# Kernel tuning notes

Hardware: AMD Instinct MI355X
Metric: run time of the kernel (lower is better)

The kernel has to match this reference:

```python
"""One inference step of a 1-layer hybrid streaming encoder (chunk-causal, CHUNK=64 frames).

Layer: adaLN-modulated RMSNorm -> parallel token mixers on the same normalised input
(A: HGRN2 gated linear recurrence with state expansion; B: chunked attention over own chunk
+ 8 previous chunks with a learned clipped relative-position bias), each branch projected to
D_MODEL, merged by per-channel sigmoid gates from the input, one output projection, gated residual;
then adaLN-modulated RMSNorm -> SwiGLU FFN, gated residual. Final RMSNorm.

Inputs:
  x_prompt (BATCH, SEQ, D_MODEL), x_sample (DEC_BATCH, DEC_SEQ, D_MODEL)
  c_prompt (BATCH, D_MODEL), c_sample (DEC_BATCH, D_MODEL)
  state_hgrn (DEPTH, DEC_BATCH, H_A, DK_A, DV_A)            recurrent matrix state of mixer A
  cache_k, cache_v (DEPTH, DEC_BATCH, min(WINDOW, PAST_LEN), H_B, DH_B)  newest rows of mixer B
  weights (leading DEPTH axis), norm_final (D_MODEL,)
Returns the tuple
  (y_prompt (BATCH, SEQ, D_MODEL),
   y_sample (DEC_BATCH, DEC_SEQ, D_MODEL),
   state_hgrn_prompt (DEPTH, BATCH, H_A, DK_A, DV_A),
   cache_k_prompt, cache_v_prompt (DEPTH, BATCH, min(WINDOW, SEQ), H_B, DH_B),
   state_hgrn_sample (DEPTH, DEC_BATCH, H_A, DK_A, DV_A),
   cache_k_sample, cache_v_sample (DEPTH, DEC_BATCH, DEC_SEQ, H_B, DH_B))
"""
import jax, jax.numpy as jnp
from jax import lax
import numpy as np

D_MODEL = 1024
BATCH = 2
SEQ = 16384
DEPTH = 1
DEC_BATCH = 32
DEC_SEQ = 64
PAST_LEN = 2048

CHUNK = 64
H_A = 4
DK_A = 128
DV_A = 128
K_A = H_A * DK_A
V_A = H_A * DV_A
H_B = 8
DH_B = 64
W_B = H_B * DH_B
N_PAST_CHUNKS = 8
WINDOW = N_PAST_CHUNKS * CHUNK
REL_CLIP = 128
NUM_REL = CHUNK + REL_CLIP
D_FF = -(-8 * D_MODEL // (3 * 256)) * 256
SPLIT_SIZES = [K_A, K_A, V_A, V_A, W_B, W_B, W_B, D_MODEL, D_MODEL]
IN_COLS = int(sum(SPLIT_SIZES))
EPS = 1e-6
NEG = -1e30


def rmsnorm(x, g):
    xf = x.astype(jnp.float32)
    y = xf * lax.rsqrt(jnp.mean(xf * xf, axis=-1, keepdims=True) + EPS) * g.astype(jnp.float32)
    return y.astype(x.dtype)


def hgrn2_recurrence(q, logf, k, v, s0):
    b, l = q.shape[:2]
    c = CHUNK if l % CHUNK == 0 else l
    n = l // c

    def to_chunks(t):
        return t.reshape(b, n, c, *t.shape[2:]).swapaxes(0, 1)

    tri = jnp.tril(jnp.ones((c, c), dtype=bool))

    def step(s, inp):
        qc, lfc, kc, vc = inp
        cum = jnp.cumsum(lfc, axis=1)
        tot = cum[:, -1]
        ref = cum[:, c // 2][:, None]
        a = jnp.einsum('bthk,bshk->bhts', qc * jnp.exp(cum - ref), kc * jnp.exp(ref - cum))
        a = jnp.where(tri, a, 0.0)
        o = (jnp.einsum('bhts,bshv->bthv', a, vc)
             + jnp.einsum('bthk,bhkv->bthv', qc * jnp.exp(cum), s))
        s_new = (jnp.exp(tot)[..., None] * s
                 + jnp.einsum('bshk,bshv->bhkv', kc * jnp.exp(tot[:, None] - cum), vc))
        return s_new, o

    s_fin, o = lax.scan(step, s0, (to_chunks(q), to_chunks(logf), to_chunks(k), to_chunks(v)))
    o = o.swapaxes(0, 1).reshape(b, l, *o.shape[3:])
    return o, s_fin


def band_attention(q, k, v, q_pos, k_pos, rel_bias):
    s = jnp.einsum('bqhd,bkhd->bhqk', q, k).astype(jnp.float32) * (DH_B ** -0.5)
    dist = q_pos[:, None] - k_pos[None, :]
    bias = rel_bias.astype(jnp.float32)[:, jnp.clip(dist, -(CHUNK - 1), REL_CLIP) + (CHUNK - 1)]
    qc = (q_pos // CHUNK)[:, None]
    kc = (k_pos // CHUNK)[None, :]
    mask = (k_pos[None, :] >= 0) & (kc <= qc) & (qc - kc <= N_PAST_CHUNKS)
    s = jnp.where(mask[None, None], s + bias[None], NEG)
    p = jax.nn.softmax(s, axis=-1).astype(v.dtype)
    return jnp.einsum('bhqk,bkhd->bqhd', p, v)


def prompt_band_attention(q, k, v, rel_bias):
    b, l, h, d = q.shape
    n = l // CHUNK
    pad = ((0, 0), (WINDOW, 0), (0, 0), (0, 0))
    kp = jnp.pad(k, pad)
    vp = jnp.pad(v, pad)

    def one_chunk(i):
        start = i * CHUNK
        qc = lax.dynamic_slice_in_dim(q, start, CHUNK, axis=1)
        kc = lax.dynamic_slice_in_dim(kp, start, WINDOW + CHUNK, axis=1)
        vc = lax.dynamic_slice_in_dim(vp, start, WINDOW + CHUNK, axis=1)
        q_pos = start + jnp.arange(CHUNK, dtype=jnp.int32)
        k_pos = start - WINDOW + jnp.arange(WINDOW + CHUNK, dtype=jnp.int32)
        return band_attention(qc, kc, vc, q_pos, k_pos, rel_bias)

    o = lax.map(one_chunk, jnp.arange(n, dtype=jnp.int32))
    return o.swapaxes(0, 1).reshape(b, l, h, d)


def mixer(h, lb, w_in, hgrn_out_norm, w_branch_a, rel_bias, w_branch_b, w_out, s0, kv_cache):
    b, l, _ = h.shape
    p = h @ w_in
    qa, fa, ia, ga, qb, kb, vb, gate_a, gate_b = jnp.split(
        p, list(np.cumsum(SPLIT_SIZES)[:-1]), axis=-1)
    f = lb + (1.0 - lb) * jax.nn.sigmoid(fa.astype(jnp.float32))
    logf = jnp.log(f).reshape(b, l, H_A, DK_A)
    k_a = (1.0 - f).reshape(b, l, H_A, DK_A)
    q_a = jax.nn.silu(qa.astype(jnp.float32)).reshape(b, l, H_A, DK_A)
    v_a = ia.astype(jnp.float32).reshape(b, l, H_A, DV_A)
    o_a, s_fin = hgrn2_recurrence(q_a, logf, k_a, v_a, s0.astype(jnp.float32))
    o_a = o_a * lax.rsqrt(jnp.mean(o_a * o_a, axis=-1, keepdims=True) + EPS)
    o_a = (o_a.reshape(b, l, V_A) * hgrn_out_norm.astype(jnp.float32)).astype(h.dtype)
    y_a = (o_a * jax.nn.silu(ga)) @ w_branch_a
    q_b = qb.reshape(b, l, H_B, DH_B)
    k_b = kb.reshape(b, l, H_B, DH_B)
    v_b = vb.reshape(b, l, H_B, DH_B)
    if kv_cache is None:
        o_b = prompt_band_attention(q_b, k_b, v_b, rel_bias)
        keep = min(WINDOW, l)
        k_rows, v_rows = k_b[:, l - keep:], v_b[:, l - keep:]
    else:
        ck, cv = kv_cache
        w = ck.shape[1]
        q_pos = PAST_LEN + jnp.arange(l, dtype=jnp.int32)
        k_pos = jnp.concatenate([PAST_LEN - w + jnp.arange(w, dtype=jnp.int32), q_pos])
        o_b = band_attention(q_b, jnp.concatenate([ck, k_b], axis=1),
                             jnp.concatenate([cv, v_b], axis=1), q_pos, k_pos, rel_bias)
        k_rows, v_rows = k_b, v_b
    y_b = o_b.reshape(b, l, W_B) @ w_branch_b
    y = (jax.nn.sigmoid(gate_a) * y_a + jax.nn.sigmoid(gate_b) * y_b) @ w_out
    return y, s_fin.astype(h.dtype), k_rows, v_rows


def trunk(x, c, states, caches_k, caches_v, w_ada, b_ada, norm_mix, w_in, hgrn_lb_logits,
          hgrn_out_norm, w_branch_a, rel_bias, w_branch_b, w_out, norm_ffn, w_ffn_in,
          w_ffn_out, norm_final):
    b = x.shape[0]
    lb_all = jnp.cumsum(jax.nn.softmax(hgrn_lb_logits.astype(jnp.float32), axis=0), axis=0)
    new_s, new_k, new_v = [], [], []
    for layer in range(DEPTH):
        mod = jax.nn.silu(c) @ w_ada[layer] + b_ada[layer]
        sh1, sc1, g1, sh2, sc2, g2 = jnp.split(mod[:, None, :], 6, axis=-1)
        h = rmsnorm(x, norm_mix[layer]) * (1.0 + sc1) + sh1
        if states is None:
            s0 = jnp.zeros((b, H_A, DK_A, DV_A), jnp.float32)
            kv = None
        else:
            s0 = states[layer]
            kv = (caches_k[layer], caches_v[layer])
        y, s_fin, k_rows, v_rows = mixer(h, lb_all[layer], w_in[layer], hgrn_out_norm[layer],
                                         w_branch_a[layer], rel_bias[layer], w_branch_b[layer],
                                         w_out[layer], s0, kv)
        x = x + g1 * y
        h = rmsnorm(x, norm_ffn[layer]) * (1.0 + sc2) + sh2
        a, u = jnp.split(h @ w_ffn_in[layer], 2, axis=-1)
        x = x + g2 * ((jax.nn.silu(a) * u) @ w_ffn_out[layer])
        new_s.append(s_fin)
        new_k.append(k_rows)
        new_v.append(v_rows)
    return rmsnorm(x, norm_final), jnp.stack(new_s), jnp.stack(new_k), jnp.stack(new_v)


def setup_inputs(seed: int = 0) -> dict:
    key = jax.random.key(seed)
    ks = jax.random.split(key, 24)
    f32 = jnp.float32

    def nrm(k, shape, scale=1.0):
        return jax.random.normal(k, shape, f32) * scale

    cache_rows = min(WINDOW, PAST_LEN)
    return {
        'x_prompt': nrm(ks[0], (BATCH, SEQ, D_MODEL)),
        'x_sample': nrm(ks[1], (DEC_BATCH, DEC_SEQ, D_MODEL)),
        'c_prompt': nrm(ks[2], (BATCH, D_MODEL)),
        'c_sample': nrm(ks[3], (DEC_BATCH, D_MODEL)),
        'state_hgrn': nrm(ks[4], (DEPTH, DEC_BATCH, H_A, DK_A, DV_A), 0.5),
        'cache_k': nrm(ks[5], (DEPTH, DEC_BATCH, cache_rows, H_B, DH_B)),
        'cache_v': nrm(ks[6], (DEPTH, DEC_BATCH, cache_rows, H_B, DH_B)),
        'w_ada': nrm(ks[7], (DEPTH, D_MODEL, 6 * D_MODEL), 0.5 * D_MODEL ** -0.5),
        'b_ada': nrm(ks[8], (DEPTH, 6 * D_MODEL), 0.02),
        'norm_mix': 1.0 + nrm(ks[9], (DEPTH, D_MODEL), 0.05),
        'w_in': nrm(ks[10], (DEPTH, D_MODEL, IN_COLS), D_MODEL ** -0.5),
        'hgrn_lb_logits': nrm(ks[11], (DEPTH + 1, K_A), 0.1),
        'hgrn_out_norm': 1.0 + nrm(ks[12], (DEPTH, V_A), 0.05),
        'w_branch_a': nrm(ks[13], (DEPTH, V_A, D_MODEL), V_A ** -0.5),
        'rel_bias': nrm(ks[14], (DEPTH, H_B, NUM_REL), 0.5),
        'w_branch_b': nrm(ks[15], (DEPTH, W_B, D_MODEL), W_B ** -0.5),
        'w_out': nrm(ks[16], (DEPTH, D_MODEL, D_MODEL), D_MODEL ** -0.5),
        'norm_ffn': 1.0 + nrm(ks[17], (DEPTH, D_MODEL), 0.05),
        'w_ffn_in': nrm(ks[18], (DEPTH, D_MODEL, 2 * D_FF), D_MODEL ** -0.5),
        'w_ffn_out': nrm(ks[19], (DEPTH, D_FF, D_MODEL), D_FF ** -0.5),
        'norm_final': 1.0 + nrm(ks[20], (D_MODEL,), 0.05),
    }


def reference(x_prompt, x_sample, c_prompt, c_sample, state_hgrn, cache_k, cache_v, w_ada, b_ada,
              norm_mix, w_in, hgrn_lb_logits, hgrn_out_norm, w_branch_a, rel_bias, w_branch_b,
              w_out, norm_ffn, w_ffn_in, w_ffn_out, norm_final):
    y_prompt, s_p, k_p, v_p = trunk(x_prompt, c_prompt, None, None, None, w_ada, b_ada, norm_mix,
                                    w_in, hgrn_lb_logits, hgrn_out_norm, w_branch_a, rel_bias,
                                    w_branch_b, w_out, norm_ffn, w_ffn_in, w_ffn_out, norm_final)
    y_sample, s_s, k_s, v_s = trunk(x_sample, c_sample, state_hgrn, cache_k, cache_v, w_ada, b_ada,
                                    norm_mix, w_in, hgrn_lb_logits, hgrn_out_norm, w_branch_a,
                                    rel_bias, w_branch_b, w_out, norm_ffn, w_ffn_in, w_ffn_out,
                                    norm_final)
    return (y_prompt, y_sample, s_p, k_p, v_p, s_s, k_s, v_s)
```

## Files before the change

### kernel.hip

```cpp
#include <hip/hip_runtime.h>
#include <hip/hip_cooperative_groups.h>
#include <cstdio>
#include <cstdint>
namespace cg = cooperative_groups;
#ifndef PROBE_DUP
#define PROBE_DUP 0
#endif

#define DI __device__ __forceinline__
#define LAS __attribute__((address_space(3)))
typedef unsigned short bf16_t;
typedef short bf16x8 __attribute__((ext_vector_type(8)));
typedef float f32x4 __attribute__((ext_vector_type(4)));
typedef float f32x2 __attribute__((ext_vector_type(2)));
typedef float f32x16 __attribute__((ext_vector_type(16)));
typedef unsigned u32x4 __attribute__((ext_vector_type(4)));
typedef unsigned u32x2 __attribute__((ext_vector_type(2)));
typedef __bf16 bf2_t __attribute__((ext_vector_type(2)));

constexpr int D = 1024, TP = 32768, TS = 2048, T = TP + TS, NCH = T / 64, NBATCH = 34;
constexpr int INC = 5632, FF = 2816;
constexpr float EPS = 1e-6f, LOG2E = 1.4426950408889634f;
constexpr size_t OFF_Y = 0, OFF_SP = (size_t)T * D, OFF_KP = OFF_SP + 131072, OFF_VP = OFF_KP + 524288, OFF_SS = OFF_VP + 524288,
                 OFF_KS = OFF_SS + 2097152, OFF_VS = OFF_KS + 1048576, OUT_TOTAL = OFF_VS + 1048576;
// ... 483 lines not shown
#pragma unroll
            for (int i = 0; i < 4; ++i) { v[j][2 * i] = bflo(x[i]); v[j][2 * i + 1] = bfhi(x[i]); s += v[j][2 * i] * v[j][2 * i] + v[j][2 * i + 1] * v[j][2 * i + 1]; } }
        const float rstd = __builtin_amdgcn_rsqf(wave_sum(s) * (1.f / D) + EPS);
#pragma unroll
        for (int j = 0; j < 2; ++j) { const int col = 8 * lane + 512 * j;
#pragma unroll
            for (int q = 0; q < 2; ++q) { const f32x4 x = {v[j][4 * q], v[j][4 * q + 1], v[j][4 * q + 2], v[j][4 * q + 3]}; *(f32x4*)(yr + col + 4 * q) = x * rstd * *(const f32x4*)(nw + col + 4 * q); } }
    }
}

DI void phase_final_norm_parts(const bf16_t* x1b, const float* part0, const float* part1, const float* g2mod, float* y, const float* nw) {
    const int tid = fresh_tid(), lane = tid & 63, wave = __builtin_amdgcn_readfirstlane(tid >> 6);
    const int gw = blockIdx.x * 8 + wave, NGW = gridDim.x * 8;
    for (int r = TP + gw; r < T; r += NGW) { const float* gb = g2mod + (size_t)batch_of(r) * 6144; const size_t po = (size_t)(r - TP) * D;
        f32x4 v[4]; float s = 0.f;
#pragma unroll
        for (int j = 0; j < 4; ++j) { const int col = 4 * lane + 256 * j; const u32x2 xb = *(const u32x2*)(x1b + (size_t)r * D + col);
            const f32x4 x = {bflo(xb.x), bfhi(xb.x), bflo(xb.y), bfhi(xb.y)};
            v[j] = x + *(const f32x4*)(gb + col) * (*(const f32x4*)(part0 + po + col) + *(const f32x4*)(part1 + po + col));
            s += (v[j][0] * v[j][0] + v[j][1] * v[j][1]) + (v[j][2] * v[j][2] + v[j][3] * v[j][3]); }
        const float rstd = __builtin_amdgcn_rsqf(wave_sum(s) * (1.f / D) + EPS);
#pragma unroll
        for (int j = 0; j < 4; ++j) { const int col = 4 * lane + 256 * j; *(f32x4*)(y + (size_t)r * D + col) = v[j] * rstd * *(const f32x4*)(nw + col); }
    }
}

DI void hgrn_u_item(const Params& p, int item, int lane) {
    const int c = item >> 5, rem = item & 31, h = rem >> 3, kt = (rem >> 1) & 3, vh = rem & 1, l31 = lane & 31, hf = lane >> 5;
    const float* CUM = (const float*)(p.ws + WS_CUM); const bf16_t* KA = (const bf16_t*)(p.ws + WS_KA); const bf16_t* VA = (const bf16_t*)(p.ws + WS_VA); bf16_t* U = (bf16_t*)(p.ws + WS_U);
    const size_t hb = (size_t)h * T * 128; const int kcol = 32 * kt + l31;
    const float tot = CUM[hb + (size_t)(c * 64 + 63) * 128 + kcol];
    bf16x8 kdf[2][2];
#pragma unroll
    for (int st = 0; st < 2; ++st) { f32x16 kd;
#pragma unroll
        for (int r = 0; r < 16; ++r) { const size_t idx = hb + (size_t)(c * 64 + 32 * st + crow(r, hf)) * 128 + kcol; kd[r] = bf2f((short)KA[idx]) * __expf(tot - CUM[idx]); }
        kdf[st][0] = pack8(kd, 0); kdf[st][1] = pack8(kd, 1); }
    const bf16x8 id0 = ident_frag(0, l31, hf), id1 = ident_frag(1, l31, hf);
#pragma unroll
    for (int vtl = 0; vtl < 2; ++vtl) { const int vt = 2 * vh + vtl; f32x16 dacc = zero16();
#pragma unroll
        for (int st = 0; st < 2; ++st) { const bf16_t* vp = VA + hb + (size_t)(c * 64 + 32 * st + l31) * 128 + 32 * vt + 8 * hf;
            f32x16 vx = zero16(); vx = MFMA32(*(const bf16x8*)vp, id0, vx); vx = MFMA32(*(const bf16x8*)(vp + 16), id1, vx);
            dacc = MFMA32(kdf[st][0], pack8(vx, 0), dacc); dacc = MFMA32(kdf[st][1], pack8(vx, 1), dacc); }
        bf16_t* up = U + ((size_t)(c * 4 + h) * 128 + 32 * vt + l31) * 128 + 32 * kt + 4 * hf;
#pragma unroll
        for (int g = 0; g < 4; ++g) { u32x2 o; o.x = pk2(dacc[4 * g], dacc[4 * g + 1]); o.y = pk2(dacc[4 * g + 2], dacc[4 * g + 3]); *(u32x2*)(up + 8 * g) = o; }
    }
}

DI void scan_prompt_item(const Params& p, int item, int lane) {
    const int bh = item >> 5, vq = item & 31, b = bh >> 2, h = bh & 3, kg = lane & 31, vv = lane >> 5;
    const float* __restrict__ DEC = (const float*)(p.ws + WS_DEC); const bf16_t* __restrict__ U = (const bf16_t*)(p.ws + WS_U); bf16_t* __restrict__ SST = (bf16_t*)(p.ws + WS_SST);
    f32x4 S0 = {0.f, 0.f, 0.f, 0.f}, S1 = {0.f, 0.f, 0.f, 0.f};
    const int v0 = 4 * vq + vv, v1 = v0 + 2;
#pragma unroll 16
    for (int n = 0; n < 256; ++n) { const int c = b * 256 + n;
        const f32x4 d = *(const f32x4*)(DEC + (size_t)c * 512 + h * 128 + 4 * kg);
        const size_t o0 = ((size_t)(c * 4 + h) * 128 + v0) * 128 + 4 * kg, o1 = ((size_t)(c * 4 + h) * 128 + v1) * 128 + 4 * kg;
        const u32x2 u0 = *(const u32x2*)(U + o0), u1 = *(const u32x2*)(U + o1);
        u32x2 s; s.x = pk2(S0[0], S0[1]); s.y = pk2(S0[2], S0[3]); *(u32x2*)(SST + o0) = s;
        s.x = pk2(S1[0], S1[1]); s.y = pk2(S1[2], S1[3]); *(u32x2*)(SST + o1) = s;
        S0[0] = d[0] * S0[0] + bflo(u0.x); S0[1] = d[1] * S0[1] + bfhi(u0.x); S0[2] = d[2] * S0[2] + bflo(u0.y); S0[3] = d[3] * S0[3] + bfhi(u0.y);
        S1[0] = d[0] * S1[0] + bflo(u1.x); S1[1] = d[1] * S1[1] + bfhi(u1.x); S1[2] = d[2] * S1[2] + bflo(u1.y); S1[3] = d[3] * S1[3] + bfhi(u1.y);
    }
    float* sp = p.out + OFF_SP + ((size_t)bh * 128 + 4 * kg) * 128;
#pragma unroll
    for (int i = 0; i < 4; ++i) { sp[(size_t)i * 128 + v0] = S0[i]; sp[(size_t)i * 128 + v1] = S1[i]; }
}
DI void scan_sample_item(const Params& p, int item, int lane) {
    const int bh = item >> 5, vq = item & 31, bs = bh >> 2, h = bh & 3, kg = lane & 31, vv = lane >> 5, c = 512 + bs;
    const float* DEC = (const float*)(p.ws + WS_DEC); const bf16_t* U = (const bf16_t*)(p.ws + WS_U); bf16_t* SST = (bf16_t*)(p.ws + WS_SST);
    const f32x4 d = *(const f32x4*)(DEC + (size_t)c * 512 + h * 128 + 4 * kg);
    const float* s0 = p.state + ((size_t)bh * 128 + 4 * kg) * 128; float* so = p.out + OFF_SS + ((size_t)bh * 128 + 4 * kg) * 128;
#pragma unroll
    for (int e = 0; e < 2; ++e) { const int v = 4 * vq + 2 * e + vv; const size_t o = ((size_t)(c * 4 + h) * 128 + v) * 128 + 4 * kg;
        const u32x2 u = *(const u32x2*)(U + o); f32x4 S;
#pragma unroll
        for (int i = 0; i < 4; ++i) S[i] = s0[(size_t)i * 128 + v];
        u32x2 s; s.x = pk2(S[0], S[1]); s.y = pk2(S[2], S[3]); *(u32x2*)(SST + o) = s;
        so[v] = d[0] * S[0] + bflo(u.x); so[128 + v] = d[1] * S[1] + bfhi(u.x); so[256 + v] = d[2] * S[2] + bflo(u.y); so[384 + v] = d[3] * S[3] + bfhi(u.y); }
}

DI void attn_item(const Params& p, int item, int lane, const LAS float* biasl, bf16_t* obase = nullptr, int opitch = 1024) {
    const int c = item >> 4, h = (item >> 1) & 7, qh = item & 1, l31 = lane & 31, hf = lane >> 5;
    bf16_t* qptr = (bf16_t*)(p.ws + WS_QOB) + (size_t)(c * 64 + qh * 32 + l31) * 1024 + 512 + h * 64;
    const bf16_t* KB = (const bf16_t*)(p.ws + WS_KB); const bf16_t* VB = (const bf16_t*)(p.ws + WS_VB);
    bf16x8 qf[4];
#pragma unroll
    for (int ks = 0; ks < 4; ++ks) qf[ks] = *(const bf16x8*)(qptr + 16 * ks + 8 * hf);
    const bf16x8 id0 = ident_frag(0, l31, hf), id1 = ident_frag(1, l31, hf);
    const LAS float* bl = biasl + h * 192;
    f32x16 OT0 = zero16(), OT1 = zero16(); float mrun = -1e30f, lsum = 0.f;
    int ntile, ncache, db0; size_t krow_first;
    if (c < 512) { const int n = c & 255, j0 = n < 8 ? n : 8; ntile = 2 * (j0 + 1); ncache = 0; db0 = 64 * j0 + 32 * qh; krow_first = (size_t)(c - j0) * 64; }
    else { ntile = 18; ncache = 16; db0 = 512 + 32 * qh; krow_first = (size_t)c * 64 - 512; }
    const int bs = c - 512;
    u32x4 nk[4], nv[4], nk2[4], nv2[4];
#define ATT_LOAD(i_) do { if ((i_) < ncache) { \
            const float* kp_ = p.cache_k + ((size_t)(bs * 512 + 32 * (i_) + l31) * 8 + h) * 64 + 8 * hf; const float* vp_ = p.cache_v + ((size_t)(bs * 512 + 32 * (i_) + l31) * 8 + h) * 64 + 8 * hf; \
            _Pragma("unroll") for (int ks = 0; ks < 4; ++ks) { nk[ks] = *(const u32x4*)(kp_ + 16 * ks); nk2[ks] = *(const u32x4*)(kp_ + 16 * ks + 4); nv[ks] = *(const u32x4*)(vp_ + 16 * ks); nv2[ks] = *(const u32x4*)(vp_ + 16 * ks + 4); } \
        } else { const size_t ro_ = ((size_t)h * T + krow_first + 32 * (i_) + l31) * 64 + 8 * hf; \
            _Pragma("unroll") for (int ks = 0; ks < 4; ++ks) { nk[ks] = *(const u32x4*)(KB + ro_ + 16 * ks); nv[ks] = *(const u32x4*)(VB + ro_ + 16 * ks); } } } while (0)
    ATT_LOAD(0);
    for (int i = 0; i < ntile; ++i) {
        bf16x8 kf[4], vf[2][2];
        if (i < ncache) {
#pragma unroll
            for (int ks = 0; ks < 4; ++ks) { u32x4 w; const f32x4 a = __builtin_bit_cast(f32x4, nk[ks]), b = __builtin_bit_cast(f32x4, nk2[ks]), e = __builtin_bit_cast(f32x4, nv[ks]), f = __builtin_bit_cast(f32x4, nv2[ks]);
                w.x = pk2(a[0], a[1]); w.y = pk2(a[2], a[3]); w.z = pk2(b[0], b[1]); w.w = pk2(b[2], b[3]); kf[ks] = __builtin_bit_cast(bf16x8, w);
                w.x = pk2(e[0], e[1]); w.y = pk2(e[2], e[3]); w.z = pk2(f[0], f[1]); w.w = pk2(f[2], f[3]); vf[ks >> 1][ks & 1] = __builtin_bit_cast(bf16x8, w); }
        } else {
#pragma unroll
            for (int ks = 0; ks < 4; ++ks) { kf[ks] = __builtin_bit_cast(bf16x8, nk[ks]); vf[ks >> 1][ks & 1] = __builtin_bit_cast(bf16x8, nv[ks]); }
        }
        if (i + 1 < ntile) ATT_LOAD(i + 1);
        asm volatile("" ::: "memory");
        f32x16 st = zero16();
#pragma unroll
        for (int ks = 0; ks < 4; ++ks) st = MFMA32(kf[ks], qf[ks], st);
        const int dbase = db0 - 32 * i + l31; float mt = -1e30f;
        if (db0 - 32 * i - 31 >= 128) { const float bc = bl[191];
#pragma unroll
            for (int r = 0; r < 16; ++r) { const float s = st[r] * (0.125f * LOG2E) + bc; st[r] = s; mt = fmaxf(mt, s); }
        } else {
#pragma unroll
            for (int r = 0; r < 16; ++r) { int dist = dbase - crow(r, hf); dist = dist > 128 ? 128 : dist; const float s = st[r] * (0.125f * LOG2E) + bl[dist + 63]; st[r] = s; mt = fmaxf(mt, s); }
        }
        mt = fmaxf(mt, __shfl_xor(mt, 32));
        const float mnew = fmaxf(mrun, mt), alpha = __builtin_amdgcn_exp2f(mrun - mnew); mrun = mnew;
        float ps = 0.f;
#pragma unroll
        for (int r = 0; r < 16; ++r) { st[r] = __builtin_amdgcn_exp2f(st[r] - mnew); ps += st[r]; }
        lsum = lsum * alpha + ps;
#pragma unroll
        for (int r = 0; r < 16; ++r) { OT0[r] *= alpha; OT1[r] *= alpha; }
        const bf16x8 pf0 = pack8(st, 0), pf1 = pack8(st, 1);
        { f32x16 vx = zero16(); vx = MFMA32(vf[0][0], id0, vx); vx = MFMA32(vf[0][1], id1, vx); OT0 = MFMA32(pack8(vx, 0), pf0, OT0); OT0 = MFMA32(pack8(vx, 1), pf1, OT0); }
        { f32x16 vx = zero16(); vx = MFMA32(vf[1][0], id0, vx); vx = MFMA32(vf[1][1], id1, vx); OT1 = MFMA32(pack8(vx, 0), pf0, OT1); OT1 = MFMA32(pack8(vx, 1), pf1, OT1); }
    }
    lsum += __shfl_xor(lsum, 32); const float inv = 1.f / lsum;
    if (obase) qptr = obase + (size_t)(c * 64 + qh * 32 + l31) * opitch + h * 64;
#pragma unroll
    for (int g = 0; g < 4; ++g) { u32x2 o; o.x = pk2(OT0[4 * g] * inv, OT0[4 * g + 1] * inv); o.y = pk2(OT0[4 * g + 2] * inv, OT0[4 * g + 3] * inv); *(u32x2*)(qptr + 8 * g + 4 * hf) = o;
        o.x = pk2(OT1[4 * g] * inv, OT1[4 * g + 1] * inv); o.y = pk2(OT1[4 * g + 2] * inv, OT1[4 * g + 3] * inv); *(u32x2*)(qptr + 32 + 8 * g + 4 * hf) = o; }
}

DI void hgrn_out_item(const Params& p, int item, int lane, bf16_t* obase = nullptr) {
    const int c = item >> 3, h = (item >> 1) & 3, tt = item & 1, l31 = lane & 31, hf = lane >> 5;
    const float* CUM = (const float*)(p.ws + WS_CUM); const bf16_t* KA = (const bf16_t*)(p.ws + WS_KA); const bf16_t* VA = (const bf16_t*)(p.ws + WS_VA);
    const bf16_t* GA = (const bf16_t*)(p.ws + WS_GA); const bf16_t* SST = (const bf16_t*)(p.ws + WS_SST);
    const int trow = c * 64 + 32 * tt + l31;
    bf16_t* qap = (bf16_t*)(p.ws + WS_QOB) + (size_t)trow * 1024 + h * 128;
    const size_t hb = (size_t)h * T * 128;
    const float* cumt = CUM + hb + (size_t)trow * 128; const float* refp = CUM + hb + (size_t)(c * 64 + 32) * 128;
    bf16x8 qd1[8], qd2[8];
#pragma unroll
    for (int ks = 0; ks < 8; ++ks) { const int k0 = 16 * ks + 8 * hf; const bf16x8 q8 = *(const bf16x8*)(qap + k0);
        const f32x4 c0 = *(const f32x4*)(cumt + k0), c1 = *(const f32x4*)(cumt + k0 + 4), r0 = *(const f32x4*)(refp + k0), r1 = *(const f32x4*)(refp + k0 + 4);
        float a[8], b[8];
#pragma unroll
        for (int j = 0; j < 8; ++j) { const float q = bf2f(q8[j]), cu = j < 4 ? c0[j & 3] : c1[j & 3], rf = j < 4 ? r0[j & 3] : r1[j & 3]; a[j] = q * __expf(cu - rf); b[j] = q * __expf(cu); }
        qd1[ks] = pack8f(a); qd2[ks] = pack8f(b); }
    f32x16 OT[4];
#pragma unroll
    for (int vt = 0; vt < 4; ++vt) OT[vt] = zero16();
    const bf16_t* sp = SST + ((size_t)(c * 4 + h) * 128 + l31) * 128 + 8 * hf;
#pragma unroll
    for (int vt = 0; vt < 4; ++vt)
#pragma unroll
        for (int ks = 0; ks < 8; ++ks) OT[vt] = MFMA32(*(const bf16x8*)(sp + (size_t)vt * 32 * 128 + 16 * ks), qd2[ks], OT[vt]);
    const bf16x8 id0 = ident_frag(0, l31, hf), id1 = ident_frag(1, l31, hf);
    for (int st = 0; st <= tt; ++st) {
        const int srow = c * 64 + 32 * st + l31; const bf16_t* kap = KA + hb + (size_t)srow * 128; const float* cums = CUM + hb + (size_t)srow * 128;
        f32x16 X = zero16();
#pragma unroll
        for (int ks = 0; ks < 8; ++ks) { const int k0 = 16 * ks + 8 * hf; const bf16x8 k8 = *(const bf16x8*)(kap + k0);
            const f32x4 c0 = *(const f32x4*)(cums + k0), c1 = *(const f32x4*)(cums + k0 + 4), r0 = *(const f32x4*)(refp + k0), r1 = *(const f32x4*)(refp + k0 + 4);
            float a[8];
#pragma unroll
            for (int j = 0; j < 8; ++j) { const float cu = j < 4 ? c0[j & 3] : c1[j & 3], rf = j < 4 ? r0[j & 3] : r1[j & 3]; a[j] = bf2f(k8[j]) * __expf(rf - cu); }
            X = MFMA32(pack8f(a), qd1[ks], X); }
        if (st == tt) {
#pragma unroll
            for (int r = 0; r < 16; ++r) if (crow(r, hf) > l31) X[r] = 0.f; }
        const bf16x8 xf0 = pack8(X, 0), xf1 = pack8(X, 1);
        const bf16_t* vp = VA + hb + (size_t)srow * 128 + 8 * hf;
#pragma unroll
        for (int vt = 0; vt < 4; ++vt) { f32x16 vx = zero16(); vx = MFMA32(*(const bf16x8*)(vp + 32 * vt), id0, vx); vx = MFMA32(*(const bf16x8*)(vp + 32 * vt + 16), id1, vx);
            OT[vt] = MFMA32(pack8(vx, 0), xf0, OT[vt]); OT[vt] = MFMA32(pack8(vx, 1), xf1, OT[vt]); }
    }
    float ss = 0.f;
#pragma unroll
    for (int vt = 0; vt < 4; ++vt)
#pragma unroll
        for (int r = 0; r < 16; ++r) ss += OT[vt][r] * OT[vt][r];
    ss += __shfl_xor(ss, 32);
    const float rstd = __builtin_amdgcn_rsqf(ss * (1.f / 128.f) + EPS);
    const bf16_t* gap = GA + hb + (size_t)trow * 128; const float* onp = p.out_norm + h * 128;
    if (obase) qap = obase + (size_t)trow * 512 + h * 128;
#pragma unroll
    for (int vt = 0; vt < 4; ++vt)
#pragma unroll
        for (int g = 0; g < 4; ++g) { const int v0 = 32 * vt + 8 * g + 4 * hf; const f32x4 on = *(const f32x4*)(onp + v0); const u32x2 ga = *(const u32x2*)(gap + v0);
            u32x2 o; o.x = pk2(OT[vt][4 * g] * rstd * on[0] * bflo(ga.x), OT[vt][4 * g + 1] * rstd * on[1] * bfhi(ga.x));
            o.y = pk2(OT[vt][4 * g + 2] * rstd * on[2] * bflo(ga.y), OT[vt][4 * g + 3] * rstd * on[3] * bfhi(ga.y)); *(u32x2*)(qap + v0) = o; }
}


#define XB_TMO      128
#define XB_XCNT(j)  (256  + 64 * (j))
#define XB_XSUB(j)  (1280 + 64 * (j))
#define XB_XGEN(j)  (2304 + 64 * (j))
#define XB_TOP      3328
#define XB_TOPGEN   3392
#define XCD_BAR_WORDS 3456
#define XB_SPIN_CAP (1u << 18)
DI unsigned xb_ld(unsigned* p)              { return __hip_atomic_load(p, __ATOMIC_RELAXED, __HIP_MEMORY_SCOPE_AGENT); }
DI unsigned xb_add(unsigned* p, unsigned v) { return __hip_atomic_fetch_add(p, v, __ATOMIC_RELAXED, __HIP_MEMORY_SCOPE_AGENT); }
DI unsigned xb_xcc_id() { return (unsigned)__builtin_amdgcn_s_getreg((3 << 11) | 20) & 0xFu; }
#define XB_SPIN(cond, bar) do { unsigned _sp = 0; while (cond) { __builtin_amdgcn_s_sleep(1); \
    if ((++_sp & 255u) == 0u) { if (xb_ld(&(bar)[XB_TMO])) break; if (_sp > XB_SPIN_CAP) { atomicAdd(&(bar)[XB_TMO], 1u); break; } } } } while (0)
struct XcdBarrier { unsigned* bar; unsigned x; volatile LAS unsigned* st; };
DI XcdBarrier xcd_barrier_post(unsigned* bar, volatile LAS unsigned* st) {
    XcdBarrier b; b.bar = bar; b.x = xb_xcc_id(); b.st = st;
    if (threadIdx.x == 0) (void)xb_add(&bar[XB_XCNT(b.x)], 1u);
    return b;
}
// ... 13 lines not shown
DI void xcd_barrier(const XcdBarrier& b) {
    asm volatile("s_waitcnt vmcnt(0)" ::: "memory");
    __syncthreads();
    if (threadIdx.x == 0) {
        unsigned* bar = b.bar;
        __builtin_amdgcn_s_waitcnt(0);
        unsigned nloc = b.st[0], nx = b.st[1];
        if (nloc == 0u) { xcd_barrier_complete(bar, b.x, nloc, nx); b.st[0] = nloc; b.st[1] = nx; }
        const unsigned old = xb_add(&bar[XB_XSUB(b.x)], 1u);
        const unsigned gen = old / nloc;
        if (old + 1u == (gen + 1u) * nloc) {
            __builtin_amdgcn_fence(__ATOMIC_RELEASE, "agent");
            asm volatile("s_waitcnt vmcnt(0)" ::: "memory");
            const unsigned og = xb_add(&bar[XB_TOP], 1u);
            const unsigned tg = og / nx;
            if (og + 1u == (tg + 1u) * nx) xb_add(&bar[XB_TOPGEN], 1u);
            else XB_SPIN(xb_ld(&bar[XB_TOPGEN]) == tg, bar);
            __builtin_amdgcn_fence(__ATOMIC_ACQUIRE, "agent");
            xb_add(&bar[XB_XGEN(b.x)], 1u);
            asm volatile("s_waitcnt vmcnt(0)" ::: "memory");
        } else {
            XB_SPIN(xb_ld(&bar[XB_XGEN(b.x)]) == gen, bar);
            __builtin_amdgcn_fence(__ATOMIC_ACQUIRE, "agent");
            asm volatile("s_waitcnt vmcnt(0)" ::: "memory");
        }
    }
    __syncthreads();
}

__global__ void __launch_bounds__(512, 2) fwd_megakernel(Params p) {
    extern __shared__ __attribute__((aligned(16))) unsigned char lds_raw[];
    LAS unsigned char* lds = (LAS unsigned char*)lds_raw;
    cg::grid_group grid = cg::this_grid();
    const int G = gridDim.x, bx = blockIdx.x;
    volatile LAS unsigned* bst = (volatile LAS unsigned*)(lds + LDS_ST_OFF);
    if (threadIdx.x < 2) bst[threadIdx.x] = 0u;
    __syncthreads();
    const XcdBarrier xbar = xcd_barrier_post((unsigned*)(p.ws + WS_BAR), bst);
    if (threadIdx.x == 0) bst[2] = xb_add((unsigned*)(p.ws + WS_BAR) + 3712 + xbar.x, 1u);
#define GRID_BAR() xcd_barrier(xbar)
    unsigned char* ws = p.ws;
    float* MOD = (float*)(ws + WS_MOD); bf16_t* H = (bf16_t*)(ws + WS_H);

    phase_prep(p, lds);
    grid.sync();
    { pg8::Gemm g{(const bf16_t*)(ws + WS_SC), (const bf16_t*)(ws + WS_WADA), 256, 6144, 1024}; pg8::StaticOrder S; S.init(256, 6144, G, bx);
      EpiMod E{MOD, p.b_ada}; pg8::gemm_phase<EpiMod, pg8::StaticOrder, true, true>(lds, g, S, E); }
    GRID_BAR();
    int cv = bx;
    { unsigned* barw = (unsigned*)(p.ws + WS_BAR); bool uni = (G & 7) == 0;
#pragma unroll
      for (int j = 0; j < 16; ++j) { const unsigned c = xb_ld(&barw[XB_XCNT(j)]); uni = uni && (j < 8 ? c == (unsigned)(G >> 3) : c == 0u); }
      if (uni) cv = (int)xbar.x + 8 * (int)bst[2];
      cv = __builtin_amdgcn_readfirstlane(cv); }
    phase_norm_mod(p.x_prompt, p.x_sample, p.norm_mix, MOD, 0, 1024, H);
#if PROBE_DUP == 1
    GRID_BAR(); phase_norm_mod(p.x_prompt, p.x_sample, p.norm_mix, MOD, 0, 1024, H);
#endif
#if PROBE_DUP == 10
    GRID_BAR(); GRID_BAR(); GRID_BAR(); GRID_BAR(); GRID_BAR(); GRID_BAR(); GRID_BAR(); GRID_BAR(); GRID_BAR(); GRID_BAR();
#endif
    GRID_BAR();
    { pg8::Gemm g{H, (const bf16_t*)(ws + WS_WIN), T, INC, 1024}; pg8::StaticOrder S; S.init(T, INC, G, cv);
      EpiIn E{(bf16_t*)(ws + WS_QOB), (bf16_t*)(ws + WS_KA), (bf16_t*)(ws + WS_VA), (bf16_t*)(ws + WS_GA), (bf16_t*)(ws + WS_KB), (bf16_t*)(ws + WS_VB),
              (bf16_t*)(p.out), (bf16_t*)(p.out) + (size_t)T * 1024, (float*)(ws + WS_CUM), (float*)(ws + WS_DEC), p.lb_logits, p.out};
      pg8::gemm_phase<EpiIn, pg8::StaticOrder, true, true>(lds, g, S, E);
#if PROBE_DUP == 2
      GRID_BAR(); pg8::gemm_phase<EpiIn, pg8::StaticOrder, true, true>(lds, g, S, E);
#endif
    }
    GRID_BAR();
    { const int tid = fresh_tid(), lane = tid & 63, wave = __builtin_amdgcn_readfirstlane(tid >> 6);
      for (int it = wave * G + bx; it < NCH * 32; it += 8 * G) hgrn_u_item(p, it, lane);
#if PROBE_DUP == 3
      for (int it = wave * G + bx; it < NCH * 32; it += 8 * G) hgrn_u_item(p, it, lane);
#endif
    }
    GRID_BAR();
    {
        const int tid = fresh_tid(), lane = tid & 63, wave = __builtin_amdgcn_readfirstlane(tid >> 6);
        LAS float* biasl = (LAS float*)lds;
        for (int i = tid; i < 8 * 192; i += 512) biasl[i] = p.rel_bias[i] * LOG2E;
        __syncthreads();
#if PROBE_DUP == 4
        if (wave != 0) { const int gw = (wave - 1) * G + bx, NGW = 7 * G; for (int it = gw; it < NCH * 16; it += NGW) attn_item(p, it, lane, biasl, (bf16_t*)(ws + WS_SST), 512); }
        GRID_BAR();
#endif
#if PROBE_DUP == 41
        if (wave == 0) { for (int it = bx; it < 256; it += G) scan_prompt_item(p, it, lane); }
        GRID_BAR();
#endif
        if (wave == 0) { for (int it = bx; it < 256; it += G) scan_prompt_item(p, it, lane); }
        else {
            const int gw = (wave - 1) * G + bx, NGW = 7 * G;
            for (int it = gw; it < 4096; it += NGW) scan_sample_item(p, it, lane);
            const int x = (int)xbar.x, ncu = (int)bst[0], nxcc = (int)bst[1], j = (int)bst[2];
            if (nxcc == 8 && x < 8 && ncu > 0 && j < ncu) {
                const int nslot = 7 * ncu, slot = (wave - 1) * ncu + j;
                for (int idx = slot; idx < 68 * 16; idx += nslot) { const int cc = idx >> 4, c = cc < 4 ? 512 + 4 * x + cc : 64 * x + (cc - 4); attn_item(p, c * 16 + (idx & 15), lane, biasl); }
            } else for (int it = gw; it < NCH * 16; it += NGW) attn_item(p, it, lane, biasl);
        }
    }
    GRID_BAR();
    { const int tid = fresh_tid(), lane = tid & 63, wave = __builtin_amdgcn_readfirstlane(tid >> 6);
#if PROBE_DUP == 5
      for (int it = wave * G + bx; it < NCH * 8; it += 8 * G) hgrn_out_item(p, it, lane, (bf16_t*)(ws + WS_U));
      GRID_BAR();
#endif
      for (int it = wave * G + bx; it < NCH * 8; it += 8 * G) hgrn_out_item(p, it, lane); }
    GRID_BAR();
    { pg8::Gemm g{(const bf16_t*)(ws + WS_QOB), (const bf16_t*)(ws + WS_WAB), T, 1024, 1024}; pg8::StaticOrder S; S.init(T, 1024, G, cv);
      EpiMerge E{(const bf16_t*)(p.out), (const bf16_t*)(p.out) + (size_t)T * 1024, (bf16_t*)(ws + WS_M)};
      pg8::gemm_phase<EpiMerge, pg8::StaticOrder, true, true>(lds, g, S, E); }
    GRID_BAR();
    const bool split_ps = G >= 64;
    { pg8::Gemm g{(const bf16_t*)(ws + WS_M), (const bf16_t*)(ws + WS_WO), T, 1024, 1024}; EpiRes<false> E{p.x_prompt, p.x_sample, nullptr, (bf16_t*)(ws + WS_X1B), MOD + 2048};
      if (split_ps) {
        { pg8::StaticOrder S; S.init(TP, 1024, G, cv); pg8::gemm_phase<EpiRes<false>, pg8::StaticOrder, true, true>(lds, g, S, E); }
        GRID_BAR();
        if (bx < 32) { pg8::StaticOrder S; S.init(TS, 1024, 32, bx, TP / 256); pg8::gemm_phase<EpiRes<false>, pg8::StaticOrder, true, true>(lds, g, S, E); }
        else phase_norm_mod_b((const bf16_t*)(ws + WS_X1B), p.norm_ffn, MOD, 3072, 4096, H, 0, TP, 32);
        GRID_BAR();
        phase_norm_mod_b((const bf16_t*)(ws + WS_X1B), p.norm_ffn, MOD, 3072, 4096, H, TP, T, 0);
      } else {
        pg8::StaticOrder S; S.init(T, 1024, G, cv); pg8::gemm_phase<EpiRes<false>, pg8::StaticOrder, true, true>(lds, g, S, E);
        GRID_BAR();
        phase_norm_mod_b((const bf16_t*)(ws + WS_X1B), p.norm_ffn, MOD, 3072, 4096, H);
      } }
    GRID_BAR();
    { pg8::Gemm g{H, (const bf16_t*)(ws + WS_WFI), T, INC, 1024}; pg8::StaticOrder S; S.init(T, INC, G, cv);
      EpiFfnIn E{(bf16_t*)(ws + WS_HID)}; pg8::gemm_phase<EpiFfnIn, pg8::StaticOrder, true, true>(lds, g, S, E);
#if PROBE_DUP == 9
      GRID_BAR(); pg8::gemm_phase<EpiFfnIn, pg8::StaticOrder, true, true>(lds, g, S, E);
#endif
    }
    GRID_BAR();
    { pg8::Gemm g{(const bf16_t*)(ws + WS_HID), (const bf16_t*)(ws + WS_WFO), T, 1024, FF}; EpiRes<true> E{nullptr, nullptr, (const bf16_t*)(ws + WS_X1B), (bf16_t*)(ws + WS_X2B), MOD + 5120};
      if (split_ps) {
        { pg8::StaticOrder S; S.init(TP, 1024, G, cv); pg8::gemm_phase<EpiRes<true>, pg8::StaticOrder, true, true>(lds, g, S, E); }
        GRID_BAR();
        float* PART = (float*)(ws + WS_CUM + 20 * MiB);
        if (bx < 64) { const int ks = bx >> 5; pg8::Gemm gs{(const bf16_t*)(ws + WS_HID) + ks * (FF / 2), (const bf16_t*)(ws + WS_WFO) + ks * (FF / 2), T, 1024, FF / 2, FF};
            pg8::StaticOrder S; S.init(TS, 1024, 32, bx & 31, TP / 256); EpiPart EP{PART + (size_t)ks * TS * D, TP}; pg8::gemm_phase<EpiPart, pg8::StaticOrder, true, true>(lds, gs, S, EP); }
        else phase_final_norm((const bf16_t*)(ws + WS_X2B), p.out, p.norm_final, 0, TP, 64);
        GRID_BAR();
        phase_final_norm_parts((const bf16_t*)(ws + WS_X1B), PART, PART + (size_t)TS * D, MOD + 5120, p.out, p.norm_final);
      } else {
        pg8::StaticOrder S; S.init(T, 1024, G, cv); pg8::gemm_phase<EpiRes<true>, pg8::StaticOrder, true, true>(lds, g, S, E);
        GRID_BAR();
        phase_final_norm((const bf16_t*)(ws + WS_X2B), p.out, p.norm_final);
      } }
}

extern "C" void kernel_launch(void* const* d_in, const int* in_sizes, int n_in, void* d_out, int out_size, void* d_ws, size_t ws_size, hipStream_t stream) {
    static int grid = 0;
    if (grid == 0) {
        if (n_in != 21 || (size_t)out_size != OUT_TOTAL || ws_size < WS_END) { fprintf(stderr, "kernel_launch: unexpected sizes n_in %d out %d ws %zu\n", n_in, out_size, ws_size); grid = -1; return; }
        int dev = 0, cus = 0, per = 0;
        (void)hipGetDevice(&dev); (void)hipDeviceGetAttribute(&cus, hipDeviceAttributeMultiprocessorCount, dev);
        (void)hipFuncSetAttribute((const void*)fwd_megakernel, hipFuncAttributeMaxDynamicSharedMemorySize, LDS_BYTES);
        (void)hipOccupancyMaxActiveBlocksPerMultiprocessor(&per, (const void*)fwd_megakernel, 512, LDS_BYTES);
        if (per < 1) per = 1;
        grid = cus * per; fprintf(stderr, "kernel_launch: grid %d (cus %d x %d)\n", grid, cus, per);
    }
    if (grid < 0) return;
    if (hipMemsetAsync((char*)d_ws + WS_BAR, 0, BAR_BYTES, stream) != hipSuccess) { fprintf(stderr, "kernel_launch: memset failed\n"); return; }
    Params p{};
    const float** f = (const float**)&p;
    for (int i = 0; i < 21; ++i) f[i] = (const float*)d_in[i];
    p.out = (float*)d_out; p.ws = (unsigned char*)d_ws;
    void* args[] = {&p};
    hipError_t e = hipLaunchCooperativeKernel((const void*)fwd_megakernel, dim3(grid), dim3(512), args, LDS_BYTES, stream);
    if (e != hipSuccess) fprintf(stderr, "cooperative launch failed: %s (grid %d)\n", hipGetErrorString(e), grid);
}
```

Before: 1.781 ms.

## Process both query halves per attention item to share K/V loads and transforms

Each attention work item now covers a full 64-row query chunk (two 32-row halves) for one head instead of one half. Every K/V tile is loaded and its identity-MFMA transpose computed once, then reused for both halves. This halves K/V global traffic and the V transpose work, but doubles per-item register state and halves the number of items, which may reduce parallelism and occupancy. Cache-path fp32 K/V loads are no longer prefetched one tile ahead; they are loaded in the same iteration, which drops the prefetch registers but can expose load latency.

```diff
diff --git a/kernel.hip b/kernel.hip
--- a/kernel.hip
+++ b/kernel.hip
@@ -589,32 +589,33 @@
         so[v] = d[0] * S[0] + bflo(u.x); so[128 + v] = d[1] * S[1] + bfhi(u.x); so[256 + v] = d[2] * S[2] + bflo(u.y); so[384 + v] = d[3] * S[3] + bfhi(u.y); }
 }
 
-DI void attn_item(const Params& p, int item, int lane, const LAS float* biasl, bf16_t* obase = nullptr, int opitch = 1024) {
-    const int c = item >> 4, h = (item >> 1) & 7, qh = item & 1, l31 = lane & 31, hf = lane >> 5;
-    bf16_t* qptr = (bf16_t*)(p.ws + WS_QOB) + (size_t)(c * 64 + qh * 32 + l31) * 1024 + 512 + h * 64;
+DI void attn_item(const Params& p, int item, int lane, const LAS float* biasl) {
+    const int c = item >> 3, h = item & 7, l31 = lane & 31, hf = lane >> 5;
     const bf16_t* KB = (const bf16_t*)(p.ws + WS_KB); const bf16_t* VB = (const bf16_t*)(p.ws + WS_VB);
-    bf16x8 qf[4];
-#pragma unroll
-    for (int ks = 0; ks < 4; ++ks) qf[ks] = *(const bf16x8*)(qptr + 16 * ks + 8 * hf);
-    const bf16x8 id0 = ident_frag(0, l31, hf), id1 = ident_frag(1, l31, hf);
+    bf16x8 qf[2][4];
+    { const bf16_t* qptr = (const bf16_t*)(p.ws + WS_QOB) + (size_t)(c * 64 + l31) * 1024 + 512 + h * 64;
+#pragma unroll
+    for (int qq = 0; qq < 2; ++qq)
+#pragma unroll
+        for (int ks = 0; ks < 4; ++ks) qf[qq][ks] = *(const bf16x8*)(qptr + (size_t)qq * 32 * 1024 + 16 * ks + 8 * hf); }
     const LAS float* bl = biasl + h * 192;
-    f32x16 OT0 = zero16(), OT1 = zero16(); float mrun = -1e30f, lsum = 0.f;
-    int ntile, ncache, db0; size_t krow_first;
-    if (c < 512) { const int n = c & 255, j0 = n < 8 ? n : 8; ntile = 2 * (j0 + 1); ncache = 0; db0 = 64 * j0 + 32 * qh; krow_first = (size_t)(c - j0) * 64; }
-    else { ntile = 18; ncache = 16; db0 = 512 + 32 * qh; krow_first = (size_t)c * 64 - 512; }
+    f32x16 OT[2][2]; float mrun[2], lsum[2];
+#pragma unroll
+    for (int qq = 0; qq < 2; ++qq) { OT[qq][0] = zero16(); OT[qq][1] = zero16(); mrun[qq] = -1e30f; lsum[qq] = 0.f; }
+    int ntile, ncache, db0, krow_first;
+    if (c < 512) { const int n = c & 255, j0 = n < 8 ? n : 8; ntile = 2 * (j0 + 1); ncache = 0; db0 = 64 * j0; krow_first = (c - j0) * 64; }
+    else { ntile = 18; ncache = 16; db0 = 512; krow_first = c * 64 - 512; }
     const int bs = c - 512;
-    u32x4 nk[4], nv[4], nk2[4], nv2[4];
-#define ATT_LOAD(i_) do { if ((i_) < ncache) { \
-            const float* kp_ = p.cache_k + ((size_t)(bs * 512 + 32 * (i_) + l31) * 8 + h) * 64 + 8 * hf; const float* vp_ = p.cache_v + ((size_t)(bs * 512 + 32 * (i_) + l31) * 8 + h) * 64 + 8 * hf; \
-            _Pragma("unroll") for (int ks = 0; ks < 4; ++ks) { nk[ks] = *(const u32x4*)(kp_ + 16 * ks); nk2[ks] = *(const u32x4*)(kp_ + 16 * ks + 4); nv[ks] = *(const u32x4*)(vp_ + 16 * ks); nv2[ks] = *(const u32x4*)(vp_ + 16 * ks + 4); } \
-        } else { const size_t ro_ = ((size_t)h * T + krow_first + 32 * (i_) + l31) * 64 + 8 * hf; \
+    u32x4 nk[4], nv[4];
+#define ATT_LOAD(i_) do { if ((i_) >= ncache) { const size_t ro_ = ((size_t)h * T + (size_t)(krow_first + 32 * (i_) + l31)) * 64 + 8 * hf; \
             _Pragma("unroll") for (int ks = 0; ks < 4; ++ks) { nk[ks] = *(const u32x4*)(KB + ro_ + 16 * ks); nv[ks] = *(const u32x4*)(VB + ro_ + 16 * ks); } } } while (0)
     ATT_LOAD(0);
     for (int i = 0; i < ntile; ++i) {
         bf16x8 kf[4], vf[2][2];
         if (i < ncache) {
-#pragma unroll
-            for (int ks = 0; ks < 4; ++ks) { u32x4 w; const f32x4 a = __builtin_bit_cast(f32x4, nk[ks]), b = __builtin_bit_cast(f32x4, nk2[ks]), e = __builtin_bit_cast(f32x4, nv[ks]), f = __builtin_bit_cast(f32x4, nv2[ks]);
+            const float* kp_ = p.cache_k + ((size_t)(bs * 512 + 32 * i + l31) * 8 + h) * 64 + 8 * hf; const float* vp_ = p.cache_v + ((size_t)(bs * 512 + 32 * i + l31) * 8 + h) * 64 + 8 * hf;
+#pragma unroll
+            for (int ks = 0; ks < 4; ++ks) { u32x4 w; const f32x4 a = *(const f32x4*)(kp_ + 16 * ks), b = *(const f32x4*)(kp_ + 16 * ks + 4), e = *(const f32x4*)(vp_ + 16 * ks), f = *(const f32x4*)(vp_ + 16 * ks + 4);
                 w.x = pk2(a[0], a[1]); w.y = pk2(a[2], a[3]); w.z = pk2(b[0], b[1]); w.w = pk2(b[2], b[3]); kf[ks] = __builtin_bit_cast(bf16x8, w);
                 w.x = pk2(e[0], e[1]); w.y = pk2(e[2], e[3]); w.z = pk2(f[0], f[1]); w.w = pk2(f[2], f[3]); vf[ks >> 1][ks & 1] = __builtin_bit_cast(bf16x8, w); }
         } else {
@@ -623,34 +624,43 @@
         }
         if (i + 1 < ntile) ATT_LOAD(i + 1);
         asm volatile("" ::: "memory");
-        f32x16 st = zero16();
-#pragma unroll
-        for (int ks = 0; ks < 4; ++ks) st = MFMA32(kf[ks], qf[ks], st);
-        const int dbase = db0 - 32 * i + l31; float mt = -1e30f;
-        if (db0 - 32 * i - 31 >= 128) { const float bc = bl[191];
-#pragma unroll
-            for (int r = 0; r < 16; ++r) { const float s = st[r] * (0.125f * LOG2E) + bc; st[r] = s; mt = fmaxf(mt, s); }
-        } else {
-#pragma unroll
-            for (int r = 0; r < 16; ++r) { int dist = dbase - crow(r, hf); dist = dist > 128 ? 128 : dist; const float s = st[r] * (0.125f * LOG2E) + bl[dist + 63]; st[r] = s; mt = fmaxf(mt, s); }
+        bf16x8 vxf[2][2];
+        const int l31b = launder(l31); const bf16x8 id0 = ident_frag(0, l31b, hf), id1 = ident_frag(1, l31b, hf);
+#pragma unroll
+        for (int dt = 0; dt < 2; ++dt) { f32x16 vx = zero16(); vx = MFMA32(vf[dt][0], id0, vx); vx = MFMA32(vf[dt][1], id1, vx); vxf[dt][0] = pack8(vx, 0); vxf[dt][1] = pack8(vx, 1); }
+#pragma unroll
+        for (int qq = 0; qq < 2; ++qq) {
+            f32x16 st = zero16();
+#pragma unroll
+            for (int ks = 0; ks < 4; ++ks) st = MFMA32(kf[ks], qf[qq][ks], st);
+            const int dq = db0 + 32 * qq - 32 * i; float mt = -1e30f;
+            if (dq - 31 >= 128) { const float bc = bl[191];
+#pragma unroll
+                for (int r = 0; r < 16; ++r) { const float s = st[r] * (0.125f * LOG2E) + bc; st[r] = s; mt = fmaxf(mt, s); }
+            } else { const int dbase = dq + l31;
+#pragma unroll
+                for (int r = 0; r < 16; ++r) { int dist = dbase - crow(r, hf); dist = dist > 128 ? 128 : dist; const float s = st[r] * (0.125f * LOG2E) + bl[dist + 63]; st[r] = s; mt = fmaxf(mt, s); }
+            }
+            mt = fmaxf(mt, __shfl_xor(mt, 32));
+            const float mnew = fmaxf(mrun[qq], mt), alpha = __builtin_amdgcn_exp2f(mrun[qq] - mnew); mrun[qq] = mnew;
+            float ps = 0.f;
+#pragma unroll
+            for (int r = 0; r < 16; ++r) { st[r] = __builtin_amdgcn_exp2f(st[r] - mnew); ps += st[r]; }
+            lsum[qq] = lsum[qq] * alpha + ps;
+#pragma unroll
+            for (int r = 0; r < 16; ++r) { OT[qq][0][r] *= alpha; OT[qq][1][r] *= alpha; }
+            const bf16x8 pf0 = pack8(st, 0), pf1 = pack8(st, 1);
+            OT[qq][0] = MFMA32(vxf[0][0], pf0, OT[qq][0]); OT[qq][0] = MFMA32(vxf[0][1], pf1, OT[qq][0]);
+            OT[qq][1] = MFMA32(vxf[1][0], pf0, OT[qq][1]); OT[qq][1] = MFMA32(vxf[1][1], pf1, OT[qq][1]);
         }
-        mt = fmaxf(mt, __shfl_xor(mt, 32));
-        const float mnew = fmaxf(mrun, mt), alpha = __builtin_amdgcn_exp2f(mrun - mnew); mrun = mnew;
-        float ps = 0.f;
-#pragma unroll
-        for (int r = 0; r < 16; ++r) { st[r] = __builtin_amdgcn_exp2f(st[r] - mnew); ps += st[r]; }
-        lsum = lsum * alpha + ps;
-#pragma unroll
-        for (int r = 0; r < 16; ++r) { OT0[r] *= alpha; OT1[r] *= alpha; }
-        const bf16x8 pf0 = pack8(st, 0), pf1 = pack8(st, 1);
-        { f32x16 vx = zero16(); vx = MFMA32(vf[0][0], id0, vx); vx = MFMA32(vf[0][1], id1, vx); OT0 = MFMA32(pack8(vx, 0), pf0, OT0); OT0 = MFMA32(pack8(vx, 1), pf1, OT0); }
-        { f32x16 vx = zero16(); vx = MFMA32(vf[1][0], id0, vx); vx = MFMA32(vf[1][1], id1, vx); OT1 = MFMA32(pack8(vx, 0), pf0, OT1); OT1 = MFMA32(pack8(vx, 1), pf1, OT1); }
-    }
-    lsum += __shfl_xor(lsum, 32); const float inv = 1.f / lsum;
-    if (obase) qptr = obase + (size_t)(c * 64 + qh * 32 + l31) * opitch + h * 64;
-#pragma unroll
-    for (int g = 0; g < 4; ++g) { u32x2 o; o.x = pk2(OT0[4 * g] * inv, OT0[4 * g + 1] * inv); o.y = pk2(OT0[4 * g + 2] * inv, OT0[4 * g + 3] * inv); *(u32x2*)(qptr + 8 * g + 4 * hf) = o;
-        o.x = pk2(OT1[4 * g] * inv, OT1[4 * g + 1] * inv); o.y = pk2(OT1[4 * g + 2] * inv, OT1[4 * g + 3] * inv); *(u32x2*)(qptr + 32 + 8 * g + 4 * hf) = o; }
+    }
+#undef ATT_LOAD
+    bf16_t* qptr = (bf16_t*)(p.ws + WS_QOB) + (size_t)(c * 64 + launder(l31)) * 1024 + 512 + h * 64;
+#pragma unroll
+    for (int qq = 0; qq < 2; ++qq) { const float l = lsum[qq] + __shfl_xor(lsum[qq], 32), inv = 1.f / l; bf16_t* op = qptr + (size_t)qq * 32 * 1024;
+#pragma unroll
+        for (int g = 0; g < 4; ++g) { u32x2 o; o.x = pk2(OT[qq][0][4 * g] * inv, OT[qq][0][4 * g + 1] * inv); o.y = pk2(OT[qq][0][4 * g + 2] * inv, OT[qq][0][4 * g + 3] * inv); *(u32x2*)(op + 8 * g + 4 * hf) = o;
+            o.x = pk2(OT[qq][1][4 * g] * inv, OT[qq][1][4 * g + 1] * inv); o.y = pk2(OT[qq][1][4 * g + 2] * inv, OT[qq][1][4 * g + 3] * inv); *(u32x2*)(op + 32 + 8 * g + 4 * hf) = o; } }
 }
 
 DI void hgrn_out_item(const Params& p, int item, int lane, bf16_t* obase = nullptr) {
@@ -830,10 +840,6 @@
         LAS float* biasl = (LAS float*)lds;
         for (int i = tid; i < 8 * 192; i += 512) biasl[i] = p.rel_bias[i] * LOG2E;
         __syncthreads();
-#if PROBE_DUP == 4
-        if (wave != 0) { const int gw = (wave - 1) * G + bx, NGW = 7 * G; for (int it = gw; it < NCH * 16; it += NGW) attn_item(p, it, lane, biasl, (bf16_t*)(ws + WS_SST), 512); }
-        GRID_BAR();
-#endif
 #if PROBE_DUP == 41
         if (wave == 0) { for (int it = bx; it < 256; it += G) scan_prompt_item(p, it, lane); }
         GRID_BAR();
@@ -845,8 +851,8 @@
             const int x = (int)xbar.x, ncu = (int)bst[0], nxcc = (int)bst[1], j = (int)bst[2];
             if (nxcc == 8 && x < 8 && ncu > 0 && j < ncu) {
                 const int nslot = 7 * ncu, slot = (wave - 1) * ncu + j;
-                for (int idx = slot; idx < 68 * 16; idx += nslot) { const int cc = idx >> 4, c = cc < 4 ? 512 + 4 * x + cc : 64 * x + (cc - 4); attn_item(p, c * 16 + (idx & 15), lane, biasl); }
-            } else for (int it = gw; it < NCH * 16; it += NGW) attn_item(p, it, lane, biasl);
+                for (int idx = slot; idx < 68 * 8; idx += nslot) { const int cc = idx >> 3, c = cc < 4 ? 512 + 4 * x + cc : 64 * x + (cc - 4); attn_item(p, c * 8 + (idx & 7), lane, biasl); }
+            } else for (int it = gw; it < NCH * 8; it += NGW) attn_item(p, it, lane, biasl);
         }
     }
     GRID_BAR();
```

New measurement: 1.736 ms. 2.5% less time.
